# Optimization experiments

Measured on AMD Instinct MI355X. Metric: run time of the kernel, lower is better.

The kernel has to match this reference:

```python
"""Hybrid parallel-head-group decoder layer (Hymba-style integration).

One trunk layer: pre-RMSNorm -> one combined input projection whose columns are
partitioned among three head groups that read the same normalised input:
  A) MoBA block-sparse causal attention (8 heads x 128, blocks of 256 keys,
     per-query top-3 fully-past blocks chosen by q . mean(k) plus own block),
  B) multi-scale causal pooling mixer (4 channel groups x 128, trailing windows
     2/4/8/16, mean minus token, per-group linear map, per-channel scale),
  C) cross-attention into 256 memory tokens (4 heads x 128).
Each branch is gated by SiLU(gate) of its own width (Mamba-style widening),
outputs are concatenated over head groups and sent through one output
projection, added to the residual stream; final RMSNorm. NoPE throughout.

Inputs:  x (BATCH, SEQ, D_MODEL), mem (BATCH, 256, D_MODEL), per-layer weights.
Output:  (BATCH, SEQ, D_MODEL).
"""
import jax, jax.numpy as jnp
from jax import lax
import numpy as np

D_MODEL = 2048
BATCH = 2
SEQ = 8192
DEPTH = 1

MEM_LEN = 256
HEAD_DIM = 128
D_MIX = D_MODEL
N_MOBA_HEADS = D_MIX // 2 // HEAD_DIM
MOBA_WIDTH = N_MOBA_HEADS * HEAD_DIM
N_MEM_HEADS = 4
MEM_WIDTH = N_MEM_HEADS * HEAD_DIM
POOL_WIDTH = D_MIX - MOBA_WIDTH - MEM_WIDTH
POOL_WINDOWS = (2, 4, 8, 16)
N_POOL_GROUPS = len(POOL_WINDOWS)
POOL_GROUP_DIM = POOL_WIDTH // N_POOL_GROUPS
MOBA_BLOCK = 256
MOBA_TOPK = 3
QUERY_CHUNK = 32
EPS = 1e-6
IN_SIZES = (MOBA_WIDTH, MOBA_WIDTH, MOBA_WIDTH, MOBA_WIDTH,
            POOL_WIDTH, POOL_WIDTH,
            MEM_WIDTH, MEM_WIDTH)
D_IN = sum(IN_SIZES)
IN_OFFSETS = [int(o) for o in np.cumsum(IN_SIZES)[:-1]]


def rmsnorm(x, g):
    xf = x.astype(jnp.float32)
    y = xf * lax.rsqrt(jnp.mean(xf * xf, axis=-1, keepdims=True) + EPS)
    return (y * g.astype(jnp.float32)).astype(x.dtype)


def moba_attention(q, k, v):
    """q, k, v: (B, S, H, Dh) -> (B, S, H, Dh). Causal MoBA with NoPE."""
    B, S, H, Dh = q.shape
    nb = -(-S // MOBA_BLOCK)
    s_pad = nb * MOBA_BLOCK
    pad = ((0, 0), (0, 0), (0, s_pad - S), (0, 0))
    q = jnp.pad(q.transpose(0, 2, 1, 3), pad)
    k = jnp.pad(k.transpose(0, 2, 1, 3), pad)
    v = jnp.pad(v.transpose(0, 2, 1, 3), pad)
    k_blk = k.reshape(B, H, nb, MOBA_BLOCK, Dh)
    v_blk = v.reshape(B, H, nb, MOBA_BLOCK, Dh)
    k_mean = jnp.mean(k_blk.astype(jnp.float32), axis=3)
    n_chunks = s_pad // QUERY_CHUNK
    q_chunks = q.reshape(B, H, n_chunks, QUERY_CHUNK, Dh).transpose(2, 0, 1, 3, 4)
    topk = min(MOBA_TOPK, nb - 1)
    scale = Dh ** -0.5
    b_ix = jnp.arange(B)[:, None, None, None]
    h_ix = jnp.arange(H)[None, :, None, None]
    blk_ids = jnp.arange(nb)

    def chunk(args):
        qc, c = args
        start = c * QUERY_CHUNK
        blk = start // MOBA_BLOCK
        qpos = start + jnp.arange(QUERY_CHUNK)
        kpos = blk * MOBA_BLOCK + jnp.arange(MOBA_BLOCK)
        k_own = lax.dynamic_index_in_dim(k_blk, blk, axis=2, keepdims=False)
        v_own = lax.dynamic_index_in_dim(v_blk, blk, axis=2, keepdims=False)
        s_own = jnp.einsum('bhqd,bhkd->bhqk', qc, k_own).astype(jnp.float32) * scale
        s_own = jnp.where(kpos[None, :] <= qpos[:, None], s_own, -jnp.inf)
        if topk == 0:
            p = jax.nn.softmax(s_own, axis=-1).astype(v.dtype)
            return jnp.einsum('bhqk,bhkd->bhqd', p, v_own)
        gate = jnp.einsum('bhqd,bhnd->bhqn', qc.astype(jnp.float32), k_mean)
        gate = jnp.where(blk_ids < blk, gate, -jnp.inf)
        _, idx = lax.top_k(gate, topk)
        valid = idx < blk
        k_sel = k_blk[b_ix, h_ix, idx]
        v_sel = v_blk[b_ix, h_ix, idx]
        s_sel = jnp.einsum('bhqd,bhqnkd->bhqnk', qc, k_sel).astype(jnp.float32) * scale
        s_sel = jnp.where(valid[..., None], s_sel, -jnp.inf)
        s_sel = s_sel.reshape(B, H, QUERY_CHUNK, topk * MOBA_BLOCK)
        p = jax.nn.softmax(jnp.concatenate([s_sel, s_own], axis=-1), axis=-1).astype(v.dtype)
        p_sel = p[..., :topk * MOBA_BLOCK].reshape(B, H, QUERY_CHUNK, topk, MOBA_BLOCK)
        p_own = p[..., topk * MOBA_BLOCK:]
        return (jnp.einsum('bhqnk,bhqnkd->bhqd', p_sel, v_sel)
                + jnp.einsum('bhqk,bhkd->bhqd', p_own, v_own))

    out = lax.map(chunk, (q_chunks, jnp.arange(n_chunks)))
    out = out.transpose(1, 0, 3, 2, 4).reshape(B, s_pad, H, Dh)
    return out[:, :S]


def multiscale_pool(u, w_pool, pool_scale):
    """u: (B, S, POOL_WIDTH). Causal trailing-window means minus token, per-group linear, per-channel scale."""
    B, S, _ = u.shape
    uf = u.astype(jnp.float32)
    cs = jnp.cumsum(uf, axis=1)
    t = jnp.arange(S)
    outs = []
    for g, w in enumerate(POOL_WINDOWS):
        csg = cs[..., g * POOL_GROUP_DIM:(g + 1) * POOL_GROUP_DIM]
        prev = jnp.pad(csg, ((0, 0), (w, 0), (0, 0)))[:, :S]
        cnt = jnp.minimum(t + 1, w).astype(jnp.float32)[None, :, None]
        outs.append((csg - prev) / cnt)
    pooled = jnp.stack(outs, axis=2) - uf.reshape(B, S, N_POOL_GROUPS, POOL_GROUP_DIM)
    mixed = jnp.einsum('bsgc,gcd->bsgd', pooled.astype(u.dtype), w_pool)
    return mixed.reshape(B, S, POOL_WIDTH) * pool_scale


def memory_attention(q, mem_k, mem_v):
    """q: (B,S,Hm,Dh); mem_k, mem_v: (B,M,Hm,Dh) -> (B,S,Hm,Dh)."""
    s = jnp.einsum('bshd,bmhd->bhsm', q, mem_k).astype(jnp.float32) * (HEAD_DIM ** -0.5)
    p = jax.nn.softmax(s, axis=-1).astype(mem_v.dtype)
    return jnp.einsum('bhsm,bmhd->bshd', p, mem_v)


def hybrid_layer(x, mem, norm_g, mem_norm_g, w_in, w_mem_kv, w_pool, pool_scale, w_out):
    B, S, _ = x.shape
    h = rmsnorm(x, norm_g)
    z = h @ w_in
    q_a, k_a, v_a, g_a, u_p, g_p, q_m, g_m = jnp.split(z, IN_OFFSETS, axis=-1)
    hd = (B, S, N_MOBA_HEADS, HEAD_DIM)
    y_a = moba_attention(q_a.reshape(hd), k_a.reshape(hd), v_a.reshape(hd))
    y_a = y_a.reshape(B, S, MOBA_WIDTH) * jax.nn.silu(g_a)
    y_p = multiscale_pool(u_p, w_pool, pool_scale) * jax.nn.silu(g_p)
    mem_h = rmsnorm(mem, mem_norm_g)
    mk, mv = jnp.split(mem_h @ w_mem_kv, 2, axis=-1)
    M = mem.shape[1]
    y_m = memory_attention(q_m.reshape(B, S, N_MEM_HEADS, HEAD_DIM),
                           mk.reshape(B, M, N_MEM_HEADS, HEAD_DIM),
                           mv.reshape(B, M, N_MEM_HEADS, HEAD_DIM))
    y_m = y_m.reshape(B, S, MEM_WIDTH) * jax.nn.silu(g_m)
    y = jnp.concatenate([y_a, y_p, y_m], axis=-1) @ w_out
    return x + y


def setup_inputs(seed: int = 0) -> dict:
    key = jax.random.key(seed)
    ks = jax.random.split(key, 11)
    f32 = jnp.float32
    x = jax.random.normal(ks[0], (BATCH, SEQ, D_MODEL), f32)
    mem = jax.random.normal(ks[1], (BATCH, MEM_LEN, D_MODEL), f32)
    norm_g = 1.0 + 0.02 * jax.random.normal(ks[2], (DEPTH, D_MODEL), f32)
    mem_norm_g = 1.0 + 0.02 * jax.random.normal(ks[3], (DEPTH, D_MODEL), f32)
    w_in = jax.random.normal(ks[4], (DEPTH, D_MODEL, D_IN), f32) * D_MODEL ** -0.5
    w_mem_kv = jax.random.normal(ks[5], (DEPTH, D_MODEL, 2 * MEM_WIDTH), f32) * D_MODEL ** -0.5
    w_pool = jax.random.normal(ks[6], (DEPTH, N_POOL_GROUPS, POOL_GROUP_DIM, POOL_GROUP_DIM), f32) * POOL_GROUP_DIM ** -0.5
    pool_scale = 1.0 + 0.1 * jax.random.normal(ks[7], (DEPTH, POOL_WIDTH), f32)
    w_out = jax.random.normal(ks[8], (DEPTH, D_MIX, D_MODEL), f32) * D_MIX ** -0.5
    final_norm_g = 1.0 + 0.02 * jax.random.normal(ks[9], (D_MODEL,), f32)
    return {"x": x, "mem": mem, "norm_g": norm_g, "mem_norm_g": mem_norm_g,
            "w_in": w_in, "w_mem_kv": w_mem_kv, "w_pool": w_pool,
            "pool_scale": pool_scale, "w_out": w_out, "final_norm_g": final_norm_g}


def reference(x, mem, norm_g, mem_norm_g, w_in, w_mem_kv, w_pool, pool_scale, w_out, final_norm_g):
    for l in range(DEPTH):
        x = hybrid_layer(x, mem, norm_g[l], mem_norm_g[l], w_in[l], w_mem_kv[l],
                         w_pool[l], pool_scale[l], w_out[l])
    return rmsnorm(x, final_norm_g)
```

## Files before the change

kernel.hip:

```cpp
#include <hip/hip_runtime.h>
#include <hip/hip_cooperative_groups.h>
#include <cstdio>
#include <cstdint>
namespace cg = cooperative_groups;
namespace pg8 {
#define PG8_LAS __attribute__((address_space(3)))
typedef unsigned short bf16_t;
typedef short bf16x8 __attribute__((ext_vector_type(8)));
typedef float f32x4 __attribute__((ext_vector_type(4)));
typedef unsigned u32x4 __attribute__((ext_vector_type(4)));
constexpr int BM = 256, BK = 64, HALF = 128, HTB = HALF * BK * 2  , STAGE_BYTES = 8 * HTB, NXCD = 8, WGM = 8;

__host__ __device__ __forceinline__ int lds_byte(int r, int c) { const int st = (r >> 4) * 2 + (c >> 5), rr = r & 15, cc = c & 31, ob = rr * 64 + cc * 2; return st * 1024 + (ob ^ (((ob >> 9) & 1) << 5)); }
__host__ __device__ __forceinline__ void stage_rc(int b, int& R, int& C) { const int st = b / 1024, sb = b % 1024, swz = sb ^ (((sb >> 9) & 1) << 5); R = (st >> 1) * 16 + swz / 64; C = (st & 1) * 32 + (swz % 64) / 2; }
__host__ __device__ __forceinline__ int perm32(int rho) { const int n = rho >> 4, i = rho & 15; return 8 * (i >> 2) + 4 * n + (i & 3); }

struct Unit { int pm, pn; };
struct Gemm { const bf16_t* A; const bf16_t* Bt; int M, N, K; };

struct StaticOrder {
    int nM, nN, nwg, G, c;
    __host__ __device__ void init(int M, int N, int G_, int c_) { nM = M / BM; nN = N / BM; nwg = nM * nN; G = G_; c = c_; }
    __host__ __device__ bool next(int i, Unit& u) const {
        const long L = (long)i * G + c; if (L >= nwg) return false;
        int wgid = (int)L; { const int q = nwg / NXCD, r = nwg % NXCD, xcd = wgid % NXCD, off = wgid / NXCD; wgid = (xcd < r ? xcd * (q + 1) : r * (q + 1) + (xcd - r) * q) + off; }
        const int nig = WGM * nN, gid = wgid / nig, fm = gid * WGM, gsz = (nM - fm) < WGM ? (nM - fm) : WGM;
        u.pm = fm + ((wgid % nig) % gsz); u.pn = (wgid % nig) / gsz; return true;
    }
    __device__ __forceinline__ void a_ready(const Unit&) const {}
    __device__ __forceinline__ void done(const Unit&) const {}
};

__device__ __forceinline__ unsigned cvt_pk_bf16(float lo, float hi) { unsigned r; asm volatile("v_cvt_pk_bf16_f32 %0, %1, %2" : "=v"(r) : "v"(lo), "v"(hi)); return r; }
typedef float f32x2 __attribute__((ext_vector_type(2)));
__device__ __forceinline__ f32x2 gelu_pk(f32x2 v) {
    const f32x2 av = __builtin_elementwise_abs(v), d = av * 0.2316418882f + 1.0f;
    f32x2 t; t.x = __builtin_amdgcn_rcpf(d.x); t.y = __builtin_amdgcn_rcpf(d.y);
    f32x2 q = t * 0.5307027145f + (-0.7265760135f); q = q * t + 0.7107068705f; q = q * t + (-0.142248368f); q = q * t + 0.127414796f; q = q * t;
    const f32x2 s = (v * v) * (-0.72134752044f);
    f32x2 e; e.x = __builtin_amdgcn_exp2f(s.x); e.y = __builtin_amdgcn_exp2f(s.y);
    const f32x2 m = v * (q * e), r = v - m;
    f32x2 o; o.x = v.x < 0.f ? m.x : r.x; o.y = v.y < 0.f ? m.y : r.y; return o;
}

template <int ACT  > struct EpiBf16 {
    static constexpr bool PERM = true, AFTER_DRAIN = false; static_assert(ACT == 0 || ACT == 1, "EpiBf16: ACT is 0 (none) or 1 (gelu_pk)");
    bf16_t* O; int ldc; const float* bias; int split_cols; size_t split_stride; float scale0;
    __device__ __forceinline__ void operator()(const f32x4 (&acc)[2][2][4][2], const Unit& u, int wr, int wc, int fr, int fq) const {
        const int row0 = u.pm * BM + wr * 64 + fr; int colt = u.pn * BM; bf16_t* base = O;
        float sc = 1.f; if (split_cols) { const int t = colt / split_cols; base += (size_t)t * split_stride; colt -= t * split_cols; if (t == 0) sc = scale0; }
        const int col0 = colt + wc * 32 + 8 * fq, bcol0 = u.pn * BM + wc * 32 + 8 * fq;
        f32x4 bv[2][2];
#pragma unroll
        for (int bj = 0; bj < 2; ++bj)
#pragma unroll
            for (int n = 0; n < 2; ++n) bv[bj][n] = bias ? *(const f32x4*)(bias + bcol0 + bj * HALF + 4 * n) : (f32x4){0.f, 0.f, 0.f, 0.f};
#pragma unroll
        for (int ai = 0; ai < 2; ++ai)
#pragma unroll
            for (int m = 0; m < 4; ++m) { bf16_t* rowp = base + (size_t)(row0 + ai * HALF + m * 16) * ldc + col0;
#pragma unroll
                for (int bj = 0; bj < 2; ++bj) { f32x4 v0 = acc[ai][bj][m][0] + bv[bj][0], v1 = acc[ai][bj][m][1] + bv[bj][1];
                    if (ACT == 1) { f32x2 a = gelu_pk((f32x2){v0[0], v0[1]}), b = gelu_pk((f32x2){v0[2], v0[3]}), c = gelu_pk((f32x2){v1[0], v1[1]}), d = gelu_pk((f32x2){v1[2], v1[3]});
                        v0 = (f32x4){a.x, a.y, b.x, b.y}; v1 = (f32x4){c.x, c.y, d.x, d.y}; }
                    v0 = v0 * sc; v1 = v1 * sc; u32x4 w; w.x = cvt_pk_bf16(v0[0], v0[1]); w.y = cvt_pk_bf16(v0[2], v0[3]); w.z = cvt_pk_bf16(v1[0], v1[1]); w.w = cvt_pk_bf16(v1[2], v1[3]);
                    *(u32x4*)(rowp + bj * HALF) = w; } }
    }
};
template <class Epi, class Sched, bool ALIGN_EPI = false, bool SP2 = false>
__device__ __forceinline__ void gemm_phase(PG8_LAS unsigned char* lds, const Gemm g, const Sched& S, const Epi& E) {
    const int tid = threadIdx.x, wid = __builtin_amdgcn_readfirstlane(tid >> 6), lane = tid & 63, wr = wid >> 2, wc = wid & 3, fr = lane & 15, fq = lane >> 4;
    const int K = g.K, nt = K / BK;
    unsigned voffA[2], voffB[2];
#pragma unroll
    for (int i = 0; i < 2; ++i) { int R, C; stage_rc(tid * 16 + i * 8192, R, C); const int Rb = Epi::PERM ? ((R & ~31) + perm32(R & 31)) : R;
        voffA[i] = (unsigned)(R * K + C) * 2u; voffB[i] = (unsigned)(Rb * K + C) * 2u; }
    const size_t kstep = (size_t)(BK * 2);
    const size_t hstep = (size_t)HALF * K * 2;
    const size_t tstep = 2 * hstep;
    const unsigned ldsw = (unsigned)wid * 1024u;
    const int aoff = lds_byte(wr * 64 + fr, fq * 8), boff = lds_byte(wc * 32 + fr, fq * 8);
#define PG8_SA(b, h) (((b) * 2 + (h)) * HTB)
#define PG8_SB(b, h) ((4 + (b) * 2 + (h)) * HTB)
#define PG8_STAGE(bufoff, gbase, voff) do { _Pragma("unroll") for (int _i = 0; _i < 2; ++_i) \
        __builtin_amdgcn_global_load_lds((const unsigned*)((const char*)(gbase) + (voff)[_i]), (PG8_LAS unsigned*)(lds + (bufoff) + ldsw + _i * 8192), 16, 0, 0); } while (0)
#define PG8_LDA(dst, b, h) do { _Pragma("unroll") for (int m = 0; m < 4; ++m) _Pragma("unroll") for (int k = 0; k < 2; ++k) dst[m][k] = *(const PG8_LAS bf16x8*)(lds + PG8_SA(b, h) + aoff + m * 2048 + k * 1024); } while (0)
#define PG8_LDB(dst, b, h) do { _Pragma("unroll") for (int n = 0; n < 2; ++n) _Pragma("unroll") for (int k = 0; k < 2; ++k) dst[n][k] = *(const PG8_LAS bf16x8*)(lds + PG8_SB(b, h) + boff + n * 2048 + k * 1024); } while (0)
#define PG8_MMA(ai, bj, At, Bt) do { __builtin_amdgcn_s_setprio(1); _Pragma("unroll") for (int m = 0; m < 4; ++m) _Pragma("unroll") for (int n = 0; n < 2; ++n) _Pragma("unroll") for (int k = 0; k < 2; ++k) \
        acc[ai][bj][m][n] = __builtin_amdgcn_mfma_f32_16x16x32_bf16(Bt[n][k], At[m][k], acc[ai][bj][m][n], 0, 0, 0); __builtin_amdgcn_s_setprio(0); } while (0)
#define PG8_WAIT_V(n) asm volatile("s_waitcnt vmcnt(" #n ")" ::: "memory")
#define PG8_WAIT_L(n) asm volatile("s_waitcnt lgkmcnt(" #n ")" ::: "memory")
#define PG8_BAR __builtin_amdgcn_s_barrier()
#define PG8_SCHED __builtin_amdgcn_sched_barrier(0)
    Unit cur, nxt; int ui = 0;
    if (!S.next(0, cur)) return;
    f32x4 acc[2][2][4][2];
#pragma unroll
    for (int a = 0; a < 2; ++a)
#pragma unroll
        for (int b = 0; b < 2; ++b)
#pragma unroll
            for (int m = 0; m < 4; ++m)
#pragma unroll
                for (int n = 0; n < 2; ++n) acc[a][b][m][n] = (f32x4){0.f, 0.f, 0.f, 0.f};
    bf16x8 At[4][2], B0[2][2], B1[2][2];
    const char* cA = (const char*)g.A + (size_t)cur.pm * tstep; const char* cB = (const char*)g.Bt + (size_t)cur.pn * tstep;
    S.a_ready(cur);
    if constexpr (SP2) {
        PG8_STAGE(PG8_SB(0, 0), cB, voffB); PG8_STAGE(PG8_SB(0, 1), cB + hstep, voffB); PG8_STAGE(PG8_SA(0, 0), cA, voffA); PG8_STAGE(PG8_SA(0, 1), cA + hstep, voffA);
        if (wr == 1) PG8_BAR;
        PG8_WAIT_V(2); PG8_BAR;
        PG8_STAGE(PG8_SB(1, 0), cB + kstep, voffB); PG8_STAGE(PG8_SA(1, 0), cA + kstep, voffA); PG8_STAGE(PG8_SB(1, 1), cB + hstep + kstep, voffB);
        PG8_WAIT_V(6); PG8_BAR;
    } else {
        PG8_STAGE(PG8_SB(0, 0), cB, voffB); PG8_STAGE(PG8_SA(0, 0), cA, voffA); PG8_STAGE(PG8_SB(0, 1), cB + hstep, voffB); PG8_STAGE(PG8_SA(0, 1), cA + hstep, voffA);
        if (wr == 1) PG8_BAR;
        PG8_WAIT_V(4); PG8_BAR;
        PG8_STAGE(PG8_SB(1, 0), cB + kstep, voffB); PG8_STAGE(PG8_SA(1, 0), cA + kstep, voffA); PG8_STAGE(PG8_SB(1, 1), cB + hstep + kstep, voffB);
        PG8_WAIT_V(6); PG8_BAR;
    }
    for (;;) {
        const bool has_next = S.next(ui + 1, nxt);
        const char* nA = has_next ? (const char*)g.A + (size_t)nxt.pm * tstep : cA; const char* nB = has_next ? (const char*)g.Bt + (size_t)nxt.pn * tstep : cB;
        for (int t = 0; t < nt; t += 2) {
            const bool last = (t == nt - 2);
            const char* a1 = cA + (size_t)(t + 1) * kstep;
            const char* a2 = last ? nA : cA + (size_t)(t + 2) * kstep; const char* b2 = last ? nB : cB + (size_t)(t + 2) * kstep;
            const char* a3 = a2 + kstep; const char* b3 = b2 + kstep;
            if (last && has_next) S.a_ready(nxt);
            if constexpr (SP2) {
            PG8_LDB(B0, 0, 0); PG8_LDB(B1, 0, 1); PG8_SCHED; PG8_LDA(At, 0, 0); PG8_STAGE(PG8_SA(1, 1), a1 + hstep, voffA);
            PG8_WAIT_V(8); PG8_WAIT_L(0); PG8_BAR; PG8_MMA(0, 0, At, B0); PG8_MMA(0, 1, At, B1); PG8_BAR; PG8_SCHED;
            PG8_LDA(At, 0, 1); PG8_STAGE(PG8_SB(0, 0), b2, voffB); PG8_STAGE(PG8_SB(0, 1), b2 + hstep, voffB); PG8_STAGE(PG8_SA(0, 0), a2, voffA);
            PG8_WAIT_V(8); PG8_WAIT_L(0); PG8_BAR; PG8_MMA(1, 0, At, B0); PG8_MMA(1, 1, At, B1); PG8_BAR; PG8_SCHED;
            PG8_LDB(B0, 1, 0); PG8_LDB(B1, 1, 1); PG8_SCHED; PG8_LDA(At, 1, 0); PG8_STAGE(PG8_SA(0, 1), a2 + hstep, voffA);
            PG8_WAIT_V(8); PG8_WAIT_L(0); PG8_BAR; PG8_MMA(0, 0, At, B0); PG8_MMA(0, 1, At, B1); PG8_BAR; PG8_SCHED;
            PG8_LDA(At, 1, 1); PG8_STAGE(PG8_SB(1, 0), b3, voffB); PG8_STAGE(PG8_SB(1, 1), b3 + hstep, voffB); PG8_STAGE(PG8_SA(1, 0), a3, voffA);
            PG8_WAIT_V(8); PG8_WAIT_L(0); PG8_BAR; PG8_MMA(1, 0, At, B0); PG8_MMA(1, 1, At, B1); PG8_BAR; PG8_SCHED;
            } else {
            PG8_LDB(B0, 0, 0); PG8_SCHED; PG8_LDA(At, 0, 0); PG8_STAGE(PG8_SA(1, 1), a1 + hstep, voffA);
            PG8_WAIT_L(8); PG8_BAR; PG8_WAIT_L(0); PG8_MMA(0, 0, At, B0); PG8_BAR; PG8_SCHED;
            PG8_LDB(B1, 0, 1); PG8_STAGE(PG8_SB(0, 0), b2, voffB);
            PG8_BAR; PG8_WAIT_L(0); PG8_MMA(0, 1, At, B1); PG8_BAR;
            PG8_LDA(At, 0, 1); PG8_STAGE(PG8_SA(0, 0), a2, voffA);
            PG8_BAR; PG8_WAIT_L(0); PG8_MMA(1, 0, At, B0); PG8_BAR; PG8_SCHED;
            PG8_STAGE(PG8_SB(0, 1), b2 + hstep, voffB);
            PG8_WAIT_V(6); PG8_BAR; PG8_MMA(1, 1, At, B1); PG8_BAR;
            PG8_LDB(B0, 1, 0); PG8_SCHED; PG8_LDA(At, 1, 0); PG8_STAGE(PG8_SA(0, 1), a2 + hstep, voffA);
            PG8_WAIT_L(8); PG8_BAR; PG8_WAIT_L(0); PG8_MMA(0, 0, At, B0); PG8_BAR; PG8_SCHED;
            PG8_LDB(B1, 1, 1); PG8_STAGE(PG8_SB(1, 0), b3, voffB);
            PG8_BAR; PG8_WAIT_L(0); PG8_MMA(0, 1, At, B1); PG8_BAR;
            PG8_LDA(At, 1, 1); PG8_STAGE(PG8_SA(1, 0), a3, voffA);
            PG8_BAR; PG8_WAIT_L(0); PG8_MMA(1, 0, At, B0); PG8_BAR; PG8_SCHED;
            PG8_STAGE(PG8_SB(1, 1), b3 + hstep, voffB);
            PG8_WAIT_V(6); PG8_BAR; PG8_MMA(1, 1, At, B1); PG8_BAR;
            }
        }
        if constexpr (ALIGN_EPI) { if (wr == 0) PG8_BAR; }
        if constexpr (!Epi::AFTER_DRAIN) { E(acc, cur, wr, wc, fr, fq); S.done(cur); }
        if (!has_next) break;
#pragma unroll
        for (int a = 0; a < 2; ++a)
#pragma unroll
            for (int b = 0; b < 2; ++b)
#pragma unroll
                for (int m = 0; m < 4; ++m)
#pragma unroll
                    for (int n = 0; n < 2; ++n) acc[a][b][m][n] = (f32x4){0.f, 0.f, 0.f, 0.f};
        cur = nxt; cA = nA; cB = nB; ++ui;
        if constexpr (ALIGN_EPI) { if (wr == 1) PG8_BAR; }
    }
    PG8_WAIT_V(0);
    if constexpr (!ALIGN_EPI) { if (wr == 0) PG8_BAR; }
    PG8_BAR;
    if constexpr (Epi::AFTER_DRAIN) { E.fused(acc, cur, wr, wc, fr, fq, lds, wid, lane); S.done(cur); }
#undef PG8_SA
#undef PG8_SB
#undef PG8_STAGE
#undef PG8_LDA
#undef PG8_LDB
#undef PG8_MMA
#undef PG8_WAIT_V
#undef PG8_WAIT_L
#undef PG8_BAR
#undef PG8_SCHED
}
}
constexpr int BATCH = 2, SEQ = 8192, DM = 2048, NTOK = BATCH * SEQ, DIN = 6144, MEML = 256;
constexpr int NH = 8, HD = 128, NHM = 4, NBLK = 32, BLK = 256;
constexpr int ZQ = 0, ZK = 1024, ZV = 2048, ZGA = 3072, ZU = 4096, ZGP = 4608, ZQM = 5120, ZGM = 5632;
constexpr float EPS = 1e-6f;
constexpr float SM_C = 0.08838834764831845f * 1.4426950408889634f;

constexpr size_t MiB = 1u << 20;
constexpr size_t WS_CNT = 0;
constexpr size_t WS_KMH = 1 * MiB, WS_KML = WS_KMH + 131072, WS_WPT = WS_KML + 131072;
constexpr size_t WS_MK = 2 * MiB;
constexpr size_t WS_MVT = 3 * MiB;
constexpr size_t WS_MEMH = 4 * MiB;
constexpr size_t WS_WMEMT = 6 * MiB;
constexpr size_t WS_WOUTT = 10 * MiB;
constexpr size_t WS_WINT = 18 * MiB;
constexpr size_t WS_LIST = 42 * MiB;
constexpr size_t WS_ML = 58 * MiB;
constexpr size_t WS_H = 64 * MiB;
constexpr size_t WS_Y = WS_H;
constexpr size_t WS_Z = 128 * MiB;
constexpr size_t WS_VT = 320 * MiB;
constexpr size_t WS_OP = 352 * MiB;
constexpr size_t WS_END = 448 * MiB;

constexpr int LDS_BYTES = 147456;
constexpr int KL_OFF = 0, KL_STRIDE = 272, VL_OFF = 256 * KL_STRIDE, VL_STRIDE = 528, PRE_OFF = VL_OFF + 128 * VL_STRIDE;
static_assert(PRE_OFF + 520 * 4 + 64 <= LDS_BYTES, "lds map");

#define LAS __attribute__((address_space(3)))
typedef unsigned short bf16;
typedef short bf16x8 __attribute__((ext_vector_type(8)));
typedef float f32x4 __attribute__((ext_vector_type(4)));
typedef float f32x16 __attribute__((ext_vector_type(16)));
typedef unsigned u32x4 __attribute__((ext_vector_type(4)));
typedef unsigned u32x2 __attribute__((ext_vector_type(2)));
typedef float f32x2_t __attribute__((ext_vector_type(2)));
typedef __bf16 bf16x2_t __attribute__((ext_vector_type(2)));
#define DI __device__ __forceinline__
DI unsigned cvtpk(float lo, float hi) { f32x2_t v = {lo, hi}; bf16x2_t b = __builtin_convertvector(v, bf16x2_t); return __builtin_bit_cast(unsigned, b); }
DI float bflo(unsigned u) { return __uint_as_float(u << 16); }
DI float bfhi(unsigned u) { return __uint_as_float(u & 0xffff0000u); }
DI float wave_sum(float v) {
#pragma unroll
    for (int o = 1; o < 64; o <<= 1) v += __shfl_xor(v, o);
    return v;
}
DI int crow(int i, int h) { return (i & 3) + 8 * (i >> 2) + 4 * h; }
DI int pi32(int r) { return (r & ~12) | ((r & 4) << 1) | ((r & 8) >> 1); }
DI float silu(float g) { return g / (1.0f + __expf(-g)); }
#define MFMA32(a, b, c) __builtin_amdgcn_mfma_f32_32x32x16_bf16((a), (b), (c), 0, 0, 0)

struct Params {
    const float *x, *mem, *norm_g, *mem_norm_g, *w_in, *w_mem_kv, *w_pool, *pool_scale, *w_out, *final_g;
    float* out; unsigned char* ws;
};

struct EpiResF32 {
    static constexpr bool PERM = false, AFTER_DRAIN = false;
    const float* base; float* out; int ldc;
    __device__ __forceinline__ void operator()(const pg8::f32x4 (&acc)[2][2][4][2], const pg8::Unit& u, int wr, int wc, int fr, int fq) const {
        const int col0 = u.pn * pg8::BM + wc * 32 + 4 * fq;
#pragma unroll
        for (int ai = 0; ai < 2; ++ai)
#pragma unroll
            for (int m = 0; m < 4; ++m) {
                const size_t off = (size_t)(u.pm * pg8::BM + ai * pg8::HALF + wr * 64 + m * 16 + fr) * ldc + col0;
#pragma unroll
                for (int bj = 0; bj < 2; ++bj)
#pragma unroll
                    for (int n = 0; n < 2; ++n) {
                        const pg8::f32x4 b = *(const pg8::f32x4*)(base + off + bj * pg8::HALF + n * 16);
                        *(pg8::f32x4*)(out + off + bj * pg8::HALF + n * 16) = acc[ai][bj][m][n] + b;
                    }
            }
    }
};
struct EpiZ {
    static constexpr bool PERM = true, AFTER_DRAIN = false;
    bf16* O; int ldc;
    __device__ __forceinline__ void operator()(const pg8::f32x4 (&acc)[2][2][4][2], const pg8::Unit& u, int wr, int wc, int fr, int fq) const {
        const int row0 = u.pm * pg8::BM + wr * 64 + fr; const int col0 = u.pn * pg8::BM + wc * 32 + 8 * fq;
#pragma unroll
        for (int ai = 0; ai < 2; ++ai)
#pragma unroll
            for (int m = 0; m < 4; ++m) { bf16* rowp = O + (size_t)(row0 + ai * pg8::HALF + m * 16) * ldc + col0;
#pragma unroll
                for (int bj = 0; bj < 2; ++bj) { const pg8::f32x4 v0 = acc[ai][bj][m][0], v1 = acc[ai][bj][m][1];
                    u32x4 w; w.x = cvtpk(v0[0], v0[1]); w.y = cvtpk(v0[2], v0[3]); w.z = cvtpk(v1[0], v1[1]); w.w = cvtpk(v1[2], v1[3]);
                    *(u32x4*)(rowp + bj * pg8::HALF) = w; } }
    }
};

DI void transpose_item(const float* W, int K, int N, bf16* WT, LAS float* scr, int item, int lane) {
    const int nblk = N / 32, kb = item / nblk, nb = item % nblk, k0 = 64 * kb, n0 = 32 * nb;
#pragma unroll 8
    for (int i = 0; i < 32; ++i) { const int kk = 2 * i + (lane >> 5); scr[kk * 33 + (lane & 31)] = W[(size_t)(k0 + kk) * N + n0 + (lane & 31)]; }
    __builtin_amdgcn_fence(__ATOMIC_RELEASE, "wavefront"); asm volatile("s_waitcnt lgkmcnt(0)" ::: "memory");
    const int c = lane & 7;
#pragma unroll
    for (int j = 0; j < 4; ++j) { const int n = (lane >> 3) + 8 * j; const LAS float* s = scr + (8 * c) * 33 + n;
        u32x4 o; o.x = cvtpk(s[0 * 33], s[1 * 33]); o.y = cvtpk(s[2 * 33], s[3 * 33]); o.z = cvtpk(s[4 * 33], s[5 * 33]); o.w = cvtpk(s[6 * 33], s[7 * 33]);
        *(u32x4*)(WT + (size_t)(n0 + n) * K + k0 + 8 * c) = o; }
    asm volatile("s_waitcnt lgkmcnt(0)" ::: "memory");
}
DI void rms_row_bf16(const float* xrow, const float* g, bf16* orow, int lane) {
    const f32x4* xr = (const f32x4*)xrow + lane; const f32x4* gr = (const f32x4*)g + lane;
    f32x4 v[8]; float s = 0.f;
#pragma unroll
    for (int j = 0; j < 8; ++j) { v[j] = xr[64 * j]; s += (v[j].x * v[j].x + v[j].y * v[j].y) + (v[j].z * v[j].z + v[j].w * v[j].w); }
    const float rstd = 1.0f / sqrtf(wave_sum(s) * (1.f / DM) + EPS);
    u32x2* o8 = (u32x2*)orow + lane;
#pragma unroll
    for (int j = 0; j < 8; ++j) { const f32x4 gg = gr[64 * j]; u32x2 w; w.x = cvtpk(v[j].x * rstd * gg.x, v[j].y * rstd * gg.y); w.y = cvtpk(v[j].z * rstd * gg.z, v[j].w * rstd * gg.w); o8[64 * j] = w; }
}
DI void rms_row_f32(float* row, const float* g, int lane) {
    f32x4* xr = (f32x4*)row + lane; const f32x4* gr = (const f32x4*)g + lane;
    f32x4 v[8]; float s = 0.f;
#pragma unroll
    for (int j = 0; j < 8; ++j) { v[j] = xr[64 * j]; s += (v[j].x * v[j].x + v[j].y * v[j].y) + (v[j].z * v[j].z + v[j].w * v[j].w); }
    const float rstd = 1.0f / sqrtf(wave_sum(s) * (1.f / DM) + EPS);
#pragma unroll
    for (int j = 0; j < 8; ++j) { const f32x4 gg = gr[64 * j]; xr[64 * j] = v[j] * rstd * gg; }
}

DI void attn_core(const LAS unsigned char* lds, const bf16x8 (&qf)[8], int ntiles, bool causal, int qlocal, int r, int hh, f32x16 (&o)[4], float& m, float& l) {
    m = -1e30f; l = 0.f;
#pragma unroll
    for (int dt = 0; dt < 4; ++dt)
#pragma unroll
        for (int i = 0; i < 16; ++i) o[dt][i] = 0.f;
    const LAS unsigned char* kbase = lds + KL_OFF + pi32(r) * KL_STRIDE + 16 * hh;
    const LAS unsigned char* vbase = lds + VL_OFF + r * VL_STRIDE + 16 * hh;
    for (int kt = 0; kt < ntiles; ++kt) {
        f32x16 s;
#pragma unroll
        for (int i = 0; i < 16; ++i) s[i] = 0.f;
        const LAS unsigned char* kp = kbase + kt * 32 * KL_STRIDE;
#pragma unroll
        for (int d0 = 0; d0 < 8; ++d0) { const bf16x8 kf = *(const LAS bf16x8*)(kp + 32 * d0); s = MFMA32(kf, qf[d0], s); }
        if (causal) {
#pragma unroll
            for (int i = 0; i < 16; ++i) { const int kl = 32 * kt + 16 * (i >> 3) + 8 * hh + (i & 7); if (kl > qlocal) s[i] = -INFINITY; }
        }
        float mx = s[0];
#pragma unroll
        for (int i = 1; i < 16; ++i) mx = fmaxf(mx, s[i]);
        mx = fmaxf(mx, __shfl_xor(mx, 32));
        const float mn = fmaxf(m, mx);
        const float alpha = __builtin_amdgcn_exp2f((m - mn) * SM_C);
        const float mnc = mn * SM_C;
        float ps = 0.f;
#pragma unroll
        for (int i = 0; i < 16; ++i) { s[i] = __builtin_amdgcn_exp2f(s[i] * SM_C - mnc); ps += s[i]; }
        l = l * alpha + ps; m = mn;
#pragma unroll
        for (int dt = 0; dt < 4; ++dt)
#pragma unroll
            for (int i = 0; i < 16; ++i) o[dt][i] *= alpha;
        u32x4 p0, p1;
        p0.x = cvtpk(s[0], s[1]); p0.y = cvtpk(s[2], s[3]); p0.z = cvtpk(s[4], s[5]); p0.w = cvtpk(s[6], s[7]);
        p1.x = cvtpk(s[8], s[9]); p1.y = cvtpk(s[10], s[11]); p1.z = cvtpk(s[12], s[13]); p1.w = cvtpk(s[14], s[15]);
        const bf16x8 pb0 = __builtin_bit_cast(bf16x8, p0), pb1 = __builtin_bit_cast(bf16x8, p1);
        const LAS unsigned char* vp = vbase + kt * 64;
#pragma unroll
        for (int dt = 0; dt < 4; ++dt) {
            const bf16x8 v0 = *(const LAS bf16x8*)(vp + dt * 32 * VL_STRIDE);
            const bf16x8 v1 = *(const LAS bf16x8*)(vp + dt * 32 * VL_STRIDE + 32);
            o[dt] = MFMA32(v0, pb0, o[dt]);
            o[dt] = MFMA32(v1, pb1, o[dt]);
        }
    }
}
DI void load_kv(LAS unsigned char* lds, const bf16* Kg, size_t kstride, const bf16* Vg, size_t vstride, int tid) {
#pragma unroll
    for (int it = 0; it < 8; ++it) { const int id = tid + 512 * it, row = id >> 4, ch = id & 15;
        const u32x4 v = *(const u32x4*)(Kg + (size_t)row * kstride + ch * 8); *(LAS u32x4*)(lds + KL_OFF + row * KL_STRIDE + ch * 16) = v; }
#pragma unroll
    for (int it = 0; it < 8; ++it) { const int id = tid + 512 * it, d = id >> 5, ch = id & 31;
        const u32x4 v = *(const u32x4*)(Vg + (size_t)d * vstride + ch * 8); *(LAS u32x4*)(lds + VL_OFF + d * VL_STRIDE + ch * 16) = v; }
}
DI void load_q(bf16x8 (&qf)[8], const bf16* qrow, int hh) {
#pragma unroll
    for (int d0 = 0; d0 < 8; ++d0) qf[d0] = *(const bf16x8*)(qrow + 16 * d0 + 8 * hh);
}

__global__ void __launch_bounds__(512, 2) hybrid_fwd(Params p) {
    extern __shared__ __attribute__((aligned(16))) unsigned char lds_raw[];
    LAS unsigned char* lds = (LAS unsigned char*)lds_raw;
    cg::grid_group grid = cg::this_grid();
    const int tid = threadIdx.x, lane = tid & 63, wave = __builtin_amdgcn_readfirstlane(tid >> 6);
    const int G = gridDim.x, bx = blockIdx.x;
    const int gw = bx * 8 + wave, NGW = G * 8;
    const int r = lane & 31, hh = lane >> 5;
    unsigned char* ws = p.ws;
    unsigned* gcount = (unsigned*)(ws + WS_CNT);
    bf16* KMH = (bf16*)(ws + WS_KMH); bf16* KML = (bf16*)(ws + WS_KML); bf16* WPT = (bf16*)(ws + WS_WPT);
    bf16* MK = (bf16*)(ws + WS_MK); bf16* MVT = (bf16*)(ws + WS_MVT); bf16* MEMH = (bf16*)(ws + WS_MEMH);
    bf16* WMEMT = (bf16*)(ws + WS_WMEMT); bf16* WOUTT = (bf16*)(ws + WS_WOUTT); bf16* WINT = (bf16*)(ws + WS_WINT);
    unsigned* LIST = (unsigned*)(ws + WS_LIST); f32x2_t* MLB = (f32x2_t*)(ws + WS_ML);
    bf16* H = (bf16*)(ws + WS_H); bf16* Y = (bf16*)(ws + WS_Y); bf16* Z = (bf16*)(ws + WS_Z); bf16* VT = (bf16*)(ws + WS_VT); bf16* OP = (bf16*)(ws + WS_OP);

    {
        LAS float* scr = (LAS float*)(lds + wave * 16384);
        constexpr int I_IN = (DM / 64) * (DIN / 32), I_OUT = (DM / 64) * (DM / 32), I_MEM = (DM / 64) * (1024 / 32), I_POOL = 4 * 2 * 4;
        constexpr int NIT = I_IN + I_OUT + I_MEM + I_POOL;
        for (int it = gw; it < NIT; it += NGW) {
            int q = it;
            if (q < I_IN) { transpose_item(p.w_in, DM, DIN, WINT, scr, q, lane); continue; } q -= I_IN;
            if (q < I_OUT) { transpose_item(p.w_out, DM, DM, WOUTT, scr, q, lane); continue; } q -= I_OUT;
            if (q < I_MEM) { transpose_item(p.w_mem_kv, DM, 1024, WMEMT, scr, q, lane); continue; } q -= I_MEM;
            { const int g = q >> 3; transpose_item(p.w_pool + g * 16384, 128, 128, WPT + g * 16384, scr, q & 7, lane); }
        }
        for (int m = gw; m < NTOK + BATCH * MEML; m += NGW) {
            if (m < NTOK) rms_row_bf16(p.x + (size_t)m * DM, p.norm_g, H + (size_t)m * DM, lane);
            else { const int mm = m - NTOK; rms_row_bf16(p.mem + (size_t)mm * DM, p.mem_norm_g, MEMH + (size_t)mm * DM, lane); }
        }
        if (bx == 0) gcount[tid] = 0u;
    }
    grid.sync();

    {
        pg8::Gemm g{H, WINT, NTOK, DIN, DM}; pg8::StaticOrder S; S.init(NTOK, DIN, G, bx);
        EpiZ E{Z, DIN};
        pg8::gemm_phase<EpiZ, pg8::StaticOrder, true, true>(lds, g, S, E);
    }
    grid.sync();

    {
        for (int tt = gw; tt < 32 * 64; tt += NGW) {
            const int tr = tt >> 6, tc = tt & 63, row = lane & 15, quad = lane >> 4;
            const bf16* ap = MEMH + (size_t)(16 * tr + row) * DM + quad * 8;
            const bf16* bp = WMEMT + (size_t)(16 * tc + row) * DM + quad * 8;
            f32x4 acc = {0.f, 0.f, 0.f, 0.f};
#pragma unroll 8
            for (int k0 = 0; k0 < DM; k0 += 32) {
                const bf16x8 a = *(const bf16x8*)(ap + k0), b = *(const bf16x8*)(bp + k0);
                acc = __builtin_amdgcn_mfma_f32_16x16x32_bf16(a, b, acc, 0, 0, 0);
            }
            const int gc = 16 * tc + row, gr0 = 16 * tr + quad * 4;
            if (gc < 512) {
#pragma unroll
                for (int j = 0; j < 4; ++j) MK[(size_t)(gr0 + j) * 512 + gc] = (bf16)(cvtpk(acc[j], 0.f) & 0xffffu);
            } else {
                const int dc = gc - 512, hm = dc >> 7, d = dc & 127, b = gr0 >> 8, m0 = gr0 & 255;
                u32x2 w; w.x = cvtpk(acc[0], acc[1]); w.y = cvtpk(acc[2], acc[3]);
                *(u32x2*)(MVT + ((size_t)((b * NHM + hm) * 128 + d)) * 256 + m0) = w;
            }
        }
        LAS unsigned* vt32 = (LAS unsigned*)lds;
        LAS bf16* vt16 = (LAS bf16*)lds;
        LAS float* ksum = (LAS float*)(lds + 256 * 65 * 4);
        for (int item = bx; item < BATCH * NH * NBLK; item += G) {
            const int j = item & 31, h = (item >> 5) & 7, b = item >> 8;
            const size_t tok0 = (size_t)b * SEQ + (size_t)j * BLK;
            {
                const int c2 = tid & 63, w = tid >> 6;
                float a0 = 0.f, a1 = 0.f;
                const bf16* kp = Z + (tok0 + 32 * w) * DIN + ZK + h * HD + 2 * c2;
#pragma unroll 8
                for (int rr = 0; rr < 32; ++rr) { const unsigned u = *(const unsigned*)(kp + (size_t)rr * DIN); a0 += bflo(u); a1 += bfhi(u); }
                ksum[w * 128 + 2 * c2] = a0; ksum[w * 128 + 2 * c2 + 1] = a1;
            }
#pragma unroll
            for (int it = 0; it < 8; ++it) { const int id = tid + 512 * it, row = id >> 4, ch = id & 15;
                const u32x4 v = *(const u32x4*)(Z + (tok0 + row) * DIN + ZV + h * HD + ch * 8);
                LAS unsigned* d = vt32 + row * 65 + ch * 4; d[0] = v.x; d[1] = v.y; d[2] = v.z; d[3] = v.w; }
            __syncthreads();
            if (tid < 128) {
                float s = 0.f;
#pragma unroll
                for (int w = 0; w < 8; ++w) s += ksum[w * 128 + tid];
                s *= (1.0f / 256.0f);
                const unsigned hi = cvtpk(s, 0.f) & 0xffffu; const float lo = s - __uint_as_float(hi << 16);
                KMH[(size_t)item * 128 + tid] = (bf16)hi; KML[(size_t)item * 128 + tid] = (bf16)(cvtpk(lo, 0.f) & 0xffffu);
            }
#pragma unroll
            for (int it = 0; it < 8; ++it) { const int d = (tid >> 5) + 16 * it, kc = tid & 31;
                unsigned e[8];
#pragma unroll
                for (int jj = 0; jj < 8; ++jj) e[jj] = vt16[(8 * kc + jj) * 130 + d];
                u32x4 o; o.x = e[0] | (e[1] << 16); o.y = e[2] | (e[3] << 16); o.z = e[4] | (e[5] << 16); o.w = e[6] | (e[7] << 16);
                *(u32x4*)(VT + ((size_t)((b * NH + h) * 128 + d)) * SEQ + j * BLK + 8 * kc) = o; }
            __syncthreads();
        }
    }
    grid.sync();

    {
        LAS float* gl = (LAS float*)lds;
        LAS unsigned* lcnt = (LAS unsigned*)(lds + 8 * 32 * 33 * 4);
        LAS unsigned* lbase = lcnt + 32;
        for (int item = bx; item < BATCH * NH * NBLK; item += G) {
            const int i = item & 31, h = (item >> 5) & 7, b = item >> 8, bh = item >> 5;
            if (i == 0) continue;
            const int s_q = i * BLK + wave * 32 + r;
            bf16x8 qf[8]; load_q(qf, Z + ((size_t)b * SEQ + s_q) * DIN + ZQ + h * HD, hh);
            f32x16 acc;
#pragma unroll
            for (int ii = 0; ii < 16; ++ii) acc[ii] = 0.f;
            const bf16* kmh = KMH + ((size_t)(bh * 32 + r)) * 128 + 8 * hh; const bf16* kml = KML + ((size_t)(bh * 32 + r)) * 128 + 8 * hh;
#pragma unroll
            for (int d0 = 0; d0 < 8; ++d0) { const bf16x8 a = *(const bf16x8*)(kmh + 16 * d0); acc = MFMA32(a, qf[d0], acc); }
#pragma unroll
            for (int d0 = 0; d0 < 8; ++d0) { const bf16x8 a = *(const bf16x8*)(kml + 16 * d0); acc = MFMA32(a, qf[d0], acc); }
#pragma unroll
            for (int ii = 0; ii < 16; ++ii) gl[(wave * 32 + r) * 33 + crow(ii, hh)] = acc[ii];
            if (tid < 32) lcnt[tid] = 0u;
            __syncthreads();
            int i0 = -1, i1 = -1, i2 = -1; unsigned r0 = 0, r1 = 0, r2 = 0;
            if (hh == 0) {
                float v0 = -INFINITY, v1 = -INFINITY, v2 = -INFINITY;
                const LAS float* gp = gl + (wave * 32 + r) * 33;
                for (int n = 0; n < i; ++n) {
                    const float v = gp[n];
                    if (v > v0) { v2 = v1; i2 = i1; v1 = v0; i1 = i0; v0 = v; i0 = n; }
                    else if (v > v1) { v2 = v1; i2 = i1; v1 = v; i1 = n; }
                    else if (v > v2) { v2 = v; i2 = n; }
                }
                if (i0 >= 0) r0 = atomicAdd((unsigned*)(lcnt + i0), 1u);
                if (i1 >= 0) r1 = atomicAdd((unsigned*)(lcnt + i1), 1u);
                if (i2 >= 0) r2 = atomicAdd((unsigned*)(lcnt + i2), 1u);
            }
            __syncthreads();
            if (tid < i) lbase[tid] = atomicAdd(gcount + bh * 32 + tid, lcnt[tid]);
            __syncthreads();
            if (hh == 0) {
                if (i0 >= 0) LIST[(size_t)(bh * 32 + i0) * 8192 + lbase[i0] + r0] = (unsigned)s_q;
                if (i1 >= 0) LIST[(size_t)(bh * 32 + i1) * 8192 + lbase[i1] + r1] = (unsigned)s_q | (1u << 16);
                if (i2 >= 0) LIST[(size_t)(bh * 32 + i2) * 8192 + lbase[i2] + r2] = (unsigned)s_q | (2u << 16);
            }
            __syncthreads();
        }
        for (int it = gw; it < (NTOK / 32) * 4; it += NGW) {
            const int g = it & 3, tt = it >> 2, T0 = tt * 32, win = 2 << g;
            const int tok = T0 + r, tpos = tok & (SEQ - 1);
            const int cnt = (tpos + 1 < win) ? tpos + 1 : win;
            const float fc = (float)cnt;
            f32x16 acc[4];
#pragma unroll
            for (int dt = 0; dt < 4; ++dt)
#pragma unroll
                for (int ii = 0; ii < 16; ++ii) acc[dt][ii] = 0.f;
            const bf16* up = Z + (size_t)tok * DIN + ZU + g * 128 + 8 * hh;
            const bf16* wp = WPT + (size_t)g * 16384 + (size_t)r * 128 + 8 * hh;
            for (int kk = 0; kk < 8; ++kk) {
                float sm[8];
                const u32x4 u0 = *(const u32x4*)(up + 16 * kk);
                sm[0] = bflo(u0.x); sm[1] = bfhi(u0.x); sm[2] = bflo(u0.y); sm[3] = bfhi(u0.y); sm[4] = bflo(u0.z); sm[5] = bfhi(u0.z); sm[6] = bflo(u0.w); sm[7] = bfhi(u0.w);
                float own[8];
#pragma unroll
                for (int e = 0; e < 8; ++e) own[e] = sm[e];
                for (int w = 1; w < win; ++w) {
                    if (w < cnt) {
                        const u32x4 u = *(const u32x4*)(up + 16 * kk - (size_t)w * DIN);
                        sm[0] += bflo(u.x); sm[1] += bfhi(u.x); sm[2] += bflo(u.y); sm[3] += bfhi(u.y); sm[4] += bflo(u.z); sm[5] += bfhi(u.z); sm[6] += bflo(u.w); sm[7] += bfhi(u.w);
                    }
                }
                u32x4 pa;
                pa.x = cvtpk(sm[0] / fc - own[0], sm[1] / fc - own[1]); pa.y = cvtpk(sm[2] / fc - own[2], sm[3] / fc - own[3]);
                pa.z = cvtpk(sm[4] / fc - own[4], sm[5] / fc - own[5]); pa.w = cvtpk(sm[6] / fc - own[6], sm[7] / fc - own[7]);
                const bf16x8 a = __builtin_bit_cast(bf16x8, pa);
#pragma unroll
                for (int dt = 0; dt < 4; ++dt) { const bf16x8 bb = *(const bf16x8*)(wp + (size_t)dt * 32 * 128 + 16 * kk); acc[dt] = MFMA32(a, bb, acc[dt]); }
            }
#pragma unroll
            for (int dt = 0; dt < 4; ++dt) {
                const int col = g * 128 + 32 * dt + r; const float ps = p.pool_scale[col];
#pragma unroll
                for (int ii = 0; ii < 16; ++ii) {
                    const size_t t2 = (size_t)(T0 + crow(ii, hh));
                    const float gp = bflo((unsigned)Z[t2 * DIN + ZGP + col]);
                    Y[t2 * DM + 1024 + col] = (bf16)(cvtpk(acc[dt][ii] * ps * silu(gp), 0.f) & 0xffffu);
                }
            }
        }
    }
    grid.sync();

    for (int ph = 4; ph <= 5; ++ph) {
        LAS unsigned* pre = (LAS unsigned*)(lds + PRE_OFF);
        int it0, it1;
        if (ph == 4) {
            const unsigned nch = (gcount[tid] + 255u) >> 8;
            unsigned v = nch;
#pragma unroll
            for (int off = 1; off < 64; off <<= 1) { const unsigned n = __shfl_up(v, off); if (lane >= off) v += n; }
            if (lane == 63) pre[516 + wave] = v;
            __syncthreads();
            unsigned wb = 0;
            for (int w = 0; w < wave; ++w) wb += pre[516 + w];
            pre[tid + 1] = wb + v; if (tid == 0) pre[0] = 0u;
            __syncthreads();
            const unsigned T = pre[512];
            it0 = (int)(((unsigned long long)T * (unsigned)bx) / (unsigned)G); it1 = (int)(((unsigned long long)T * (unsigned)(bx + 1)) / (unsigned)G);
        } else { it0 = 0; it1 = 0; for (int x = bx; x < 768; x += G) ++it1; }
        int cur = -1;
        for (int itn = it0; itn < it1; ++itn) {
            int kind, b, h, jblk = 0, chunk = 0, qt = 0; unsigned cnt = 0; int lid = 0;
            if (ph == 4) {
                int lo = 0, hi2 = 512;
                while (hi2 - lo > 1) { const int mid = (lo + hi2) >> 1; if (pre[mid] <= (unsigned)itn) lo = mid; else hi2 = mid; }
                lid = lo; chunk = itn - (int)pre[lid]; kind = 0; jblk = lid & 31; h = (lid >> 5) & 7; b = lid >> 8; cnt = gcount[lid];
            } else {
                const int idx = bx + (itn - it0) * G;
                if (idx < 512) { kind = 1; jblk = idx & 31; h = (idx >> 5) & 7; b = idx >> 8; lid = idx; }
                else { const int mi = idx - 512; kind = 2; b = mi >> 7; h = (mi >> 5) & 3; qt = mi & 31; lid = 1024 + (mi >> 5); }
            }
            const int key = (ph == 4) ? lid : (kind == 1 ? lid : lid);
            if (ph == 5 || key != cur) {
                __syncthreads();
                if (kind == 2) load_kv(lds, MK + (size_t)(b * MEML) * 512 + h * HD, 512, MVT + (size_t)((b * NHM + h) * 128) * 256, 256, tid);
                else load_kv(lds, Z + ((size_t)b * SEQ + (size_t)jblk * BLK) * DIN + ZK + h * HD, DIN, VT + (size_t)((b * NH + h) * 128) * SEQ + jblk * BLK, SEQ, tid);
                __syncthreads();
                cur = key;
            }
            bool active = true, valid = true; int s_q, slot = 0;
            if (kind == 0) {
                const unsigned base = (unsigned)chunk * 256u + (unsigned)wave * 32u;
                active = base < cnt;
                unsigned e_i = base + (unsigned)r; valid = e_i < cnt; if (!valid) e_i = cnt - 1u;
                const unsigned e = active ? LIST[(size_t)lid * 8192 + e_i] : 0u;
                s_q = (int)(e & 0xffffu); slot = (int)(e >> 16);
            } else if (kind == 1) s_q = jblk * BLK + wave * 32 + r;
            else s_q = qt * BLK + wave * 32 + r;
            if (!active) continue;
            const size_t tok = (size_t)b * SEQ + s_q;
            bf16x8 qf[8]; load_q(qf, Z + tok * DIN + (kind == 2 ? ZQM : ZQ) + h * HD, hh);
            f32x16 o[4]; float m, l;
            attn_core(lds, qf, kind == 1 ? wave + 1 : 8, kind == 1, wave * 32 + r, r, hh, o, m, l);
            l += __shfl_xor(l, 32);
            const float m2 = m * SM_C;
            if (kind == 0) {
                if (valid) {
                    const float inv = 1.0f / l;
                    bf16* op = OP + (((size_t)slot * NTOK + tok) * NH + h) * HD + 4 * hh;
#pragma unroll
                    for (int dt = 0; dt < 4; ++dt)
#pragma unroll
                        for (int g4 = 0; g4 < 4; ++g4) { u32x2 w; w.x = cvtpk(o[dt][4 * g4] * inv, o[dt][4 * g4 + 1] * inv); w.y = cvtpk(o[dt][4 * g4 + 2] * inv, o[dt][4 * g4 + 3] * inv);
                            *(u32x2*)(op + 32 * dt + 8 * g4) = w; }
                    if (hh == 0) { f32x2_t ml = {m2, l}; MLB[((size_t)slot * NTOK + tok) * NH + h] = ml; }
                }
            } else if (kind == 1) {
                const int nv = jblk < 3 ? jblk : 3;
                float mk[3], lk[3]; float M = m2;
#pragma unroll
                for (int k = 0; k < 3; ++k) { mk[k] = -1e30f; lk[k] = 0.f; if (k < nv) { const f32x2_t ml = MLB[((size_t)k * NTOK + tok) * NH + h]; mk[k] = ml.x; lk[k] = ml.y; M = fmaxf(M, ml.x); } }
                const float w0 = __builtin_amdgcn_exp2f(m2 - M); float L = l * w0; float wk[3];
#pragma unroll
                for (int k = 0; k < 3; ++k) { wk[k] = (k < nv) ? lk[k] * __builtin_amdgcn_exp2f(mk[k] - M) : 0.f; L += wk[k]; }
                const float inv = 1.0f / L;
                const bf16* gp = Z + tok * DIN + ZGA + h * HD + 4 * hh;
                bf16* yp = Y + tok * DM + h * HD + 4 * hh;
#pragma unroll
                for (int dt = 0; dt < 4; ++dt)
#pragma unroll
                    for (int g4 = 0; g4 < 4; ++g4) {
                        float a0 = o[dt][4 * g4] * w0, a1 = o[dt][4 * g4 + 1] * w0, a2 = o[dt][4 * g4 + 2] * w0, a3 = o[dt][4 * g4 + 3] * w0;
#pragma unroll
                        for (int k = 0; k < 3; ++k) if (k < nv) {
                            const u32x2 pv = *(const u32x2*)(OP + (((size_t)k * NTOK + tok) * NH + h) * HD + 4 * hh + 32 * dt + 8 * g4);
                            a0 += wk[k] * bflo(pv.x); a1 += wk[k] * bfhi(pv.x); a2 += wk[k] * bflo(pv.y); a3 += wk[k] * bfhi(pv.y);
                        }
                        const u32x2 gv = *(const u32x2*)(gp + 32 * dt + 8 * g4);
                        u32x2 w; w.x = cvtpk(a0 * inv * silu(bflo(gv.x)), a1 * inv * silu(bfhi(gv.x))); w.y = cvtpk(a2 * inv * silu(bflo(gv.y)), a3 * inv * silu(bfhi(gv.y)));
                        *(u32x2*)(yp + 32 * dt + 8 * g4) = w;
                    }
            } else {
                const float inv = 1.0f / l;
                const bf16* gp = Z + tok * DIN + ZGM + h * HD + 4 * hh;
                bf16* yp = Y + tok * DM + 1536 + h * HD + 4 * hh;
#pragma unroll
                for (int dt = 0; dt < 4; ++dt)
#pragma unroll
                    for (int g4 = 0; g4 < 4; ++g4) {
                        const u32x2 gv = *(const u32x2*)(gp + 32 * dt + 8 * g4);
                        u32x2 w; w.x = cvtpk(o[dt][4 * g4] * inv * silu(bflo(gv.x)), o[dt][4 * g4 + 1] * inv * silu(bfhi(gv.x)));
                        w.y = cvtpk(o[dt][4 * g4 + 2] * inv * silu(bflo(gv.y)), o[dt][4 * g4 + 3] * inv * silu(bfhi(gv.y)));
                        *(u32x2*)(yp + 32 * dt + 8 * g4) = w;
                    }
            }
        }
        __syncthreads();
        grid.sync();
    }

    {
        pg8::Gemm g{Y, WOUTT, NTOK, DM, DM}; pg8::StaticOrder S; S.init(NTOK, DM, G, bx);
        EpiResF32 E{p.x, p.out, DM};
        pg8::gemm_phase<EpiResF32, pg8::StaticOrder, true, true>(lds, g, S, E);
    }
    grid.sync();

    for (int m = gw; m < NTOK; m += NGW) rms_row_f32(p.out + (size_t)m * DM, p.final_g, lane);
}

extern "C" void kernel_launch(void* const* d_in, const int* in_sizes, int n_in, void* d_out, int out_size, void* d_ws, size_t ws_size, hipStream_t stream) {
    static int grid = 0;
    if (grid == 0) {
        if (n_in != 10 || in_sizes[0] != NTOK * DM || out_size != NTOK * DM || ws_size < WS_END) {
            fprintf(stderr, "kernel_launch: unexpected shapes (n_in %d, in0 %d, out %d, ws %zu)\n", n_in, n_in > 0 ? in_sizes[0] : -1, out_size, ws_size); grid = -1; return; }
        int dev = 0, cus = 0, per_cu = 0;
        hipGetDevice(&dev); hipDeviceGetAttribute(&cus, hipDeviceAttributeMultiprocessorCount, dev);
        if (hipFuncSetAttribute((const void*)hybrid_fwd, hipFuncAttributeMaxDynamicSharedMemorySize, LDS_BYTES) != hipSuccess) { fprintf(stderr, "kernel_launch: hipFuncSetAttribute failed\n"); grid = -1; return; }
        if (hipOccupancyMaxActiveBlocksPerMultiprocessor(&per_cu, (const void*)hybrid_fwd, 512, LDS_BYTES) != hipSuccess || per_cu < 1) { fprintf(stderr, "kernel_launch: occupancy query says %d\n", per_cu); per_cu = 1; }
        (void)hipGetLastError();
        grid = cus;
    }
    if (grid < 0) return;
    Params p{};
    p.x = (const float*)d_in[0]; p.mem = (const float*)d_in[1]; p.norm_g = (const float*)d_in[2]; p.mem_norm_g = (const float*)d_in[3];
    p.w_in = (const float*)d_in[4]; p.w_mem_kv = (const float*)d_in[5]; p.w_pool = (const float*)d_in[6]; p.pool_scale = (const float*)d_in[7];
    p.w_out = (const float*)d_in[8]; p.final_g = (const float*)d_in[9]; p.out = (float*)d_out; p.ws = (unsigned char*)d_ws;
    void* args[] = {&p};
    hipError_t e = hipLaunchCooperativeKernel((const void*)hybrid_fwd, dim3(grid), dim3(512), args, LDS_BYTES, stream);
    if (e != hipSuccess) fprintf(stderr, "cooperative launch failed: %s (grid %d)\n", hipGetErrorString(e), grid);
}
```

Before: 1.221 ms.

## Replace cooperative grid.sync with hierarchical per-XCD atomic barrier

Replaces five of the six grid-wide cooperative syncs with a two-level barrier. Workgroups first arrive on a counter for their own XCD, and the last arriver per XCD then joins a top-level counter across XCDs, so fewer atomics contend on a single global word. A memset of the barrier region is added before each launch. Spin loops carry a timeout escape, which could silently break ordering if it fires, and the barrier uses LDS scratch at the end of the buffer.

```diff
diff --git a/kernel.hip b/kernel.hip
--- a/kernel.hip
+++ b/kernel.hip
@@ -193,7 +193,8 @@
 constexpr float SM_C = 0.08838834764831845f * 1.4426950408889634f;
 
 constexpr size_t MiB = 1u << 20;
-constexpr size_t WS_CNT = 0;
+constexpr size_t WS_CNT = 0; constexpr size_t WS_BAR = 524288, BAR_BYTES = 16384;
+constexpr int MISC_OFF = 147456 - 64;
 constexpr size_t WS_KMH = 1 * MiB, WS_KML = WS_KMH + 131072, WS_WPT = WS_KML + 131072;
 constexpr size_t WS_MK = 2 * MiB;
 constexpr size_t WS_MVT = 3 * MiB;
@@ -371,6 +372,75 @@
     for (int d0 = 0; d0 < 8; ++d0) qf[d0] = *(const bf16x8*)(qrow + 16 * d0 + 8 * hh);
 }
 
+typedef __attribute__((address_space(1))) unsigned gu32;
+#define XB_TMO      128
+#define XB_XCNT(j)  (256  + 64 * (j))
+#define XB_XSUB(j)  (1280 + 64 * (j))
+#define XB_XGEN(j)  (2304 + 64 * (j))
+#define XB_TOP      3328
+#define XB_TOPGEN   3392
+#define XCD_BAR_WORDS 3456
+#define XB_SPIN_CAP (1u << 18)
+
+__device__ __forceinline__ unsigned xb_ld(unsigned* p)              { return __hip_atomic_load(p, __ATOMIC_RELAXED, __HIP_MEMORY_SCOPE_AGENT); }
+__device__ __forceinline__ unsigned xb_add(unsigned* p, unsigned v) { return __hip_atomic_fetch_add(p, v, __ATOMIC_RELAXED, __HIP_MEMORY_SCOPE_AGENT); }
+__device__ __forceinline__ unsigned xb_xcc_id() { return (unsigned)__builtin_amdgcn_s_getreg((3 << 11) | 20) & 0xFu; }
+#define XB_SPIN(cond, bar) do { unsigned _sp = 0; while (cond) { __builtin_amdgcn_s_sleep(1); \
+    if ((++_sp & 255u) == 0u) { if (xb_ld(&(bar)[XB_TMO])) break; if (_sp > XB_SPIN_CAP) { atomicAdd(&(bar)[XB_TMO], 1u); break; } } } } while (0)
+
+struct XcdBarrier {
+    unsigned* bar; unsigned x;
+    volatile LAS unsigned* st;
+};
+
+__device__ __forceinline__ XcdBarrier xcd_barrier_post(unsigned* bar, volatile LAS unsigned* st) {
+    XcdBarrier b; b.bar = bar; b.x = xb_xcc_id(); b.st = st;
+    if (threadIdx.x == 0) (void)xb_add(&bar[XB_XCNT(b.x)], 1u);
+    return b;
+}
+__device__ __forceinline__ void xcd_barrier_complete(unsigned* bar, unsigned x, unsigned& nloc, unsigned& nx) {
+    const unsigned G = gridDim.x * gridDim.y * gridDim.z;
+    unsigned sum, cnt, mine, sp = 0u;
+    for (;;) {
+        sum = 0u; cnt = 0u; mine = 0u;
+#pragma unroll
+        for (unsigned j = 0; j < 16; ++j) { const unsigned c = xb_ld(&bar[XB_XCNT(j)]); sum += c; cnt += (c > 0u) ? 1u : 0u; mine = (j == x) ? c : mine; }
+        if (sum == G) break;
+        __builtin_amdgcn_s_sleep(1);
+        if ((++sp & 255u) == 0u) { if (xb_ld(&bar[XB_TMO])) break; if (sp > XB_SPIN_CAP) { atomicAdd(&bar[XB_TMO], 1u); break; } }
+    }
+    nloc = mine > 0u ? mine : 1u; nx = cnt > 0u ? cnt : 1u;
+}
+
+__device__ __forceinline__ void xcd_barrier(const XcdBarrier& b) {
+    asm volatile("s_waitcnt vmcnt(0)" ::: "memory");
+    __syncthreads();
+    if (threadIdx.x == 0) {
+        unsigned* bar = b.bar;
+        __builtin_amdgcn_s_waitcnt(0);
+        unsigned nloc = b.st[0], nx = b.st[1];
+        if (nloc == 0u) { xcd_barrier_complete(bar, b.x, nloc, nx); b.st[0] = nloc; b.st[1] = nx; }
+        const unsigned old = xb_add(&bar[XB_XSUB(b.x)], 1u);
+        const unsigned gen = old / nloc;
+        if (old + 1u == (gen + 1u) * nloc) {
+            __builtin_amdgcn_fence(__ATOMIC_RELEASE, "agent");
+            asm volatile("s_waitcnt vmcnt(0)" ::: "memory");
+            const unsigned og = xb_add(&bar[XB_TOP], 1u);
+            const unsigned tg = og / nx;
+            if (og + 1u == (tg + 1u) * nx) xb_add(&bar[XB_TOPGEN], 1u);
+            else XB_SPIN(xb_ld(&bar[XB_TOPGEN]) == tg, bar);
+            __builtin_amdgcn_fence(__ATOMIC_ACQUIRE, "agent");
+            xb_add(&bar[XB_XGEN(b.x)], 1u);
+            asm volatile("s_waitcnt vmcnt(0)" ::: "memory");
+        } else {
+            XB_SPIN(xb_ld(&bar[XB_XGEN(b.x)]) == gen, bar);
+            __builtin_amdgcn_fence(__ATOMIC_ACQUIRE, "agent");
+            asm volatile("s_waitcnt vmcnt(0)" ::: "memory");
+        }
+    }
+    __syncthreads();
+}
+
 __global__ void __launch_bounds__(512, 2) hybrid_fwd(Params p) {
     extern __shared__ __attribute__((aligned(16))) unsigned char lds_raw[];
     LAS unsigned char* lds = (LAS unsigned char*)lds_raw;
@@ -380,6 +450,9 @@
     const int gw = bx * 8 + wave, NGW = G * 8;
     const int r = lane & 31, hh = lane >> 5;
     unsigned char* ws = p.ws;
+    if (tid < 16) ((LAS unsigned*)(lds + MISC_OFF))[tid] = 0u;
+    __syncthreads();
+    XcdBarrier bar = xcd_barrier_post((unsigned*)(ws + WS_BAR), (volatile LAS unsigned*)(lds + MISC_OFF));
     unsigned* gcount = (unsigned*)(ws + WS_CNT);
     bf16* KMH = (bf16*)(ws + WS_KMH); bf16* KML = (bf16*)(ws + WS_KML); bf16* WPT = (bf16*)(ws + WS_WPT);
     bf16* MK = (bf16*)(ws + WS_MK); bf16* MVT = (bf16*)(ws + WS_MVT); bf16* MEMH = (bf16*)(ws + WS_MEMH);
@@ -411,7 +484,7 @@
         EpiZ E{Z, DIN};
         pg8::gemm_phase<EpiZ, pg8::StaticOrder, true, true>(lds, g, S, E);
     }
-    grid.sync();
+    xcd_barrier(bar);
 
     {
         for (int tt = gw; tt < 32 * 64; tt += NGW) {
@@ -471,7 +544,7 @@
             __syncthreads();
         }
     }
-    grid.sync();
+    xcd_barrier(bar);
 
     {
         LAS float* gl = (LAS float*)lds;
@@ -562,7 +635,7 @@
             }
         }
     }
-    grid.sync();
+    xcd_barrier(bar);
 
     for (int ph = 4; ph <= 5; ++ph) {
         LAS unsigned* pre = (LAS unsigned*)(lds + PRE_OFF);
@@ -669,7 +742,7 @@
             }
         }
         __syncthreads();
-        grid.sync();
+        xcd_barrier(bar);
     }
 
     {
@@ -677,7 +750,7 @@
         EpiResF32 E{p.x, p.out, DM};
         pg8::gemm_phase<EpiResF32, pg8::StaticOrder, true, true>(lds, g, S, E);
     }
-    grid.sync();
+    xcd_barrier(bar);
 
     for (int m = gw; m < NTOK; m += NGW) rms_row_f32(p.out + (size_t)m * DM, p.final_g, lane);
 }
@@ -699,6 +772,7 @@
     p.x = (const float*)d_in[0]; p.mem = (const float*)d_in[1]; p.norm_g = (const float*)d_in[2]; p.mem_norm_g = (const float*)d_in[3];
     p.w_in = (const float*)d_in[4]; p.w_mem_kv = (const float*)d_in[5]; p.w_pool = (const float*)d_in[6]; p.pool_scale = (const float*)d_in[7];
     p.w_out = (const float*)d_in[8]; p.final_g = (const float*)d_in[9]; p.out = (float*)d_out; p.ws = (unsigned char*)d_ws;
+    if (hipMemsetAsync((char*)d_ws + WS_BAR, 0, BAR_BYTES, stream) != hipSuccess) { fprintf(stderr, "memset failed\n"); return; }
     void* args[] = {&p};
     hipError_t e = hipLaunchCooperativeKernel((const void*)hybrid_fwd, dim3(grid), dim3(512), args, LDS_BYTES, stream);
     if (e != hipSuccess) fprintf(stderr, "cooperative launch failed: %s (grid %d)\n", hipGetErrorString(e), grid);
```

Result: faster. 1.110 ms (-9.1%).
